# Kernel optimization log

Hardware: AMD Instinct MI355X
Metric: run time of the kernel (lower is better)

The kernel has to match this reference:

```python
"""Hybrid decoder trunk (YOCO-style dual path).

The first DEPTH//2 layers use RWKV-7 time mixing: a generalized delta rule with
data-dependent decay and a vector-valued state. After the last of these layers,
including its channel mixer, one shared K/V is projected from the RMS-normalised
residual stream. Every later layer uses sliding-window (128) grouped-query
attention with learned per-head sinks over that shared K/V, evaluated in banded
128-query blocks, with no positional encoding. Every layer is a Conformer-style
macaron: a half-step SwiGLU FFN, then the token mixer, then a second half-step
SwiGLU FFN. Each sub-layer is wrapped in a sandwich RMSNorm, and the post-norm
output is what gets added to the residual stream.

Inputs : x (BATCH, SEQ, D_MODEL) float32 plus learned parameters.
Output : (BATCH, SEQ, D_MODEL).
"""
import jax, jax.numpy as jnp
from jax import lax

D_MODEL = 1024
BATCH = 4
SEQ = 4096
DEPTH = 2

N_A_LAYERS = DEPTH // 2
N_B_LAYERS = DEPTH - N_A_LAYERS

D_FF = 2816
RMS_EPS = 1e-6

RWKV_HEAD = 64
RWKV_HEADS = D_MODEL // RWKV_HEAD
DECAY_LORA = 64
AAA_LORA = 64
GATE_LORA = 128
GN_EPS = 64e-5

ATT_HEAD = 64
Q_HEADS = D_MODEL // ATT_HEAD
KV_HEADS = 4
GROUP = Q_HEADS // KV_HEADS
WINDOW = 128
BLOCK = 128
KV_WIDTH = KV_HEADS * ATT_HEAD
MASK_VALUE = -1e30


def rms_norm(x, g):
    xf = x.astype(jnp.float32)
    y = xf * lax.rsqrt(jnp.mean(xf * xf, axis=-1, keepdims=True) + RMS_EPS)
    return (y * g.astype(jnp.float32)).astype(x.dtype)


def swiglu(x, w_in, w_out):
    gate, up = jnp.split(x @ w_in, 2, axis=-1)
    return (jax.nn.silu(gate) * up) @ w_out


def rwkv7_time_mix(x, mu, w_rkv, w_o, w0, w1, w2, a0, a1, a2, g1, g2,
                   k_k, k_a, r_k, gn_g, gn_b):
    """RWKV-7 time mixing. x: (B, T, C) -> (B, T, C)."""
    B, T, C = x.shape
    H, N = RWKV_HEADS, RWKV_HEAD
    f32 = jnp.float32
    x_prev = jnp.pad(x, ((0, 0), (1, 0), (0, 0)))[:, :-1]
    xx = x_prev - x
    xr, xw, xk, xv, xa, xg = [x + xx * mu[i] for i in range(6)]

    r = xr @ w_rkv[0]
    k = xk @ w_rkv[1]
    v = xv @ w_rkv[2]
    w = -jax.nn.softplus(-(w0 + jnp.tanh(xw @ w1) @ w2)) - 0.5
    decay = jnp.exp(-jnp.exp(w.astype(f32)))
    a = jax.nn.sigmoid(a0 + (xa @ a1) @ a2)
    g = jax.nn.sigmoid(xg @ g1) @ g2

    heads = lambda t: t.reshape(B, T, H, N).astype(f32)
    kk = heads(k * k_k)
    kk = kk / jnp.maximum(jnp.linalg.norm(kk, axis=-1, keepdims=True), 1e-12)
    k = k * (1.0 + (a - 1.0) * k_a)
    r_h, k_h, v_h, a_h, w_h = heads(r), heads(k), heads(v), heads(a), heads(decay)
    b_h = kk * a_h

    def step(S, inp):
        r_t, w_t, k_t, v_t, kk_t, b_t = inp
        sa = jnp.einsum('bhij,bhj->bhi', S, -kk_t)
        S = (S * w_t[:, :, None, :] + sa[..., None] * b_t[:, :, None, :]
             + v_t[..., None] * k_t[:, :, None, :])
        y = jnp.einsum('bhij,bhj->bhi', S, r_t)
        return S, y

    xs = tuple(jnp.moveaxis(t, 1, 0) for t in (r_h, w_h, k_h, v_h, kk, b_h))
    S0 = jnp.zeros((B, H, N, N), f32)
    _, y = lax.scan(step, S0, xs)
    y = jnp.moveaxis(y, 0, 1)

    mean = jnp.mean(y, axis=-1, keepdims=True)
    var = jnp.mean(jnp.square(y - mean), axis=-1, keepdims=True)
    y = ((y - mean) * lax.rsqrt(var + GN_EPS)).reshape(B, T, C)
    y = y * gn_g.astype(f32) + gn_b.astype(f32)
    bonus = jnp.sum(r_h * k_h * r_k.astype(f32), axis=-1, keepdims=True) * v_h
    y = (y + bonus.reshape(B, T, C)).astype(x.dtype)
    return (y * g) @ w_o


def swa_sinks(xq, k_sh, v_sh, w_q, b_q, w_o, b_o, sinks):
    """Causal sliding-window GQA with per-head sinks over shared K/V.
    xq: (B, T, C); k_sh, v_sh: (B, T, KV_HEADS, ATT_HEAD)."""
    B, T, _ = xq.shape
    NB = T // BLOCK
    q = (xq @ w_q + b_q).reshape(B, NB, BLOCK, KV_HEADS, GROUP, ATT_HEAD)

    def banded(t):
        t = t.reshape(B, NB, BLOCK, KV_HEADS, ATT_HEAD)
        prev = jnp.pad(t, ((0, 0), (1, 0), (0, 0), (0, 0), (0, 0)))[:, :-1]
        return jnp.concatenate([prev, t], axis=2)

    kb, vb = banded(k_sh), banded(v_sh)
    s = jnp.einsum('bnqkgd,bnskd->bnkgqs', q, kb).astype(jnp.float32) * (ATT_HEAD ** -0.5)
    blk = jnp.arange(NB)[:, None, None] * BLOCK
    q_pos = blk + jnp.arange(BLOCK)[None, :, None]
    k_pos = blk - BLOCK + jnp.arange(2 * BLOCK)[None, None, :]
    valid = (k_pos >= 0) & (k_pos <= q_pos) & (q_pos - k_pos < WINDOW)
    s = jnp.where(valid[None, :, None, None], s, MASK_VALUE)
    sink = jnp.broadcast_to(
        sinks.astype(jnp.float32).reshape(1, 1, KV_HEADS, GROUP, 1, 1), s.shape[:-1] + (1,))
    p = jax.nn.softmax(jnp.concatenate([s, sink], axis=-1), axis=-1)[..., :-1]
    o = jnp.einsum('bnkgqs,bnskd->bnqkgd', p.astype(vb.dtype), vb)
    o = o.reshape(B, T, Q_HEADS * ATT_HEAD)
    return o @ w_o + b_o


def setup_inputs(seed: int = 0) -> dict:
    key = jax.random.key(seed)
    ks = iter(jax.random.split(key, 32))
    D, NA, NBL = D_MODEL, N_A_LAYERS, N_B_LAYERS
    f32 = jnp.float32

    def nrm(shape, scale):
        return scale * jax.random.normal(next(ks), shape, f32)

    def uni(shape, lo, hi):
        return jax.random.uniform(next(ks), shape, f32, lo, hi)

    return {
        "x": nrm((BATCH, SEQ, D), 1.0),
        "norm_g": 1.0 + nrm((DEPTH, 6, D), 0.05),
        "ffn_w_in": nrm((DEPTH, 2, D, 2 * D_FF), D ** -0.5),
        "ffn_w_out": nrm((DEPTH, 2, D_FF, D), D_FF ** -0.5),
        "rwkv_mu": uni((NA, 6, D), 0.0, 1.0),
        "rwkv_w_rkv": nrm((NA, 3, D, D), D ** -0.5),
        "rwkv_w_o": nrm((NA, D, D), D ** -0.5),
        "rwkv_w0": uni((NA, D), -6.0, -1.0),
        "rwkv_w1": nrm((NA, D, DECAY_LORA), D ** -0.5),
        "rwkv_w2": nrm((NA, DECAY_LORA, D), 0.1 * DECAY_LORA ** -0.5),
        "rwkv_a0": nrm((NA, D), 0.1),
        "rwkv_a1": nrm((NA, D, AAA_LORA), D ** -0.5),
        "rwkv_a2": nrm((NA, AAA_LORA, D), 0.1 * AAA_LORA ** -0.5),
        "rwkv_g1": nrm((NA, D, GATE_LORA), D ** -0.5),
        "rwkv_g2": nrm((NA, GATE_LORA, D), GATE_LORA ** -0.5),
        "rwkv_k_k": 0.85 + nrm((NA, D), 0.05),
        "rwkv_k_a": 1.0 + nrm((NA, D), 0.05),
        "rwkv_r_k": nrm((NA, RWKV_HEADS, RWKV_HEAD), 0.1),
        "rwkv_gn_g": 1.0 + nrm((NA, D), 0.05),
        "rwkv_gn_b": nrm((NA, D), 0.02),
        "kv_norm_g": 1.0 + nrm((D,), 0.05),
        "w_kv": nrm((D, 2 * KV_WIDTH), D ** -0.5),
        "b_kv": nrm((2 * KV_WIDTH,), 0.02),
        "attn_w_q": nrm((NBL, D, Q_HEADS * ATT_HEAD), D ** -0.5),
        "attn_b_q": nrm((NBL, Q_HEADS * ATT_HEAD), 0.02),
        "attn_w_o": nrm((NBL, Q_HEADS * ATT_HEAD, D), (Q_HEADS * ATT_HEAD) ** -0.5),
        "attn_b_o": nrm((NBL, D), 0.02),
        "attn_sinks": nrm((NBL, Q_HEADS), 1.0),
    }


def reference(x, norm_g, ffn_w_in, ffn_w_out,
              rwkv_mu, rwkv_w_rkv, rwkv_w_o, rwkv_w0, rwkv_w1, rwkv_w2,
              rwkv_a0, rwkv_a1, rwkv_a2, rwkv_g1, rwkv_g2, rwkv_k_k, rwkv_k_a,
              rwkv_r_k, rwkv_gn_g, rwkv_gn_b,
              kv_norm_g, w_kv, b_kv,
              attn_w_q, attn_b_q, attn_w_o, attn_b_o, attn_sinks):
    B, T, _ = x.shape
    h = x
    k_sh = v_sh = None
    for layer in range(DEPTH):
        g = norm_g[layer]
        h = h + 0.5 * rms_norm(swiglu(rms_norm(h, g[0]), ffn_w_in[layer, 0], ffn_w_out[layer, 0]), g[1])
        u = rms_norm(h, g[2])
        if layer < N_A_LAYERS:
            i = layer
            m = rwkv7_time_mix(u, rwkv_mu[i], rwkv_w_rkv[i], rwkv_w_o[i], rwkv_w0[i],
                               rwkv_w1[i], rwkv_w2[i], rwkv_a0[i], rwkv_a1[i], rwkv_a2[i],
                               rwkv_g1[i], rwkv_g2[i], rwkv_k_k[i], rwkv_k_a[i],
                               rwkv_r_k[i], rwkv_gn_g[i], rwkv_gn_b[i])
        else:
            j = layer - N_A_LAYERS
            m = swa_sinks(u, k_sh, v_sh, attn_w_q[j], attn_b_q[j], attn_w_o[j],
                          attn_b_o[j], attn_sinks[j])
        h = h + rms_norm(m, g[3])
        h = h + 0.5 * rms_norm(swiglu(rms_norm(h, g[4]), ffn_w_in[layer, 1], ffn_w_out[layer, 1]), g[5])
        if layer == N_A_LAYERS - 1:
            kv = rms_norm(h, kv_norm_g) @ w_kv + b_kv
            k_sh = kv[..., :KV_WIDTH].reshape(B, T, KV_HEADS, ATT_HEAD)
            v_sh = kv[..., KV_WIDTH:].reshape(B, T, KV_HEADS, ATT_HEAD)
    return h
```

## Files before the change

kernel.hip:

```cpp
#include <hip/hip_runtime.h>
#include <hip/hip_cooperative_groups.h>
#include <cstdio>
#include <cstdint>
namespace cg = cooperative_groups;

#define LAS __attribute__((address_space(3)))
typedef unsigned short bf16_t;
typedef short bf16x8 __attribute__((ext_vector_type(8)));
typedef short bf16x4 __attribute__((ext_vector_type(4)));
typedef float f32x4 __attribute__((ext_vector_type(4)));
typedef float f32x2 __attribute__((ext_vector_type(2)));
typedef unsigned u32x4 __attribute__((ext_vector_type(4)));
typedef unsigned u32x2 __attribute__((ext_vector_type(2)));

constexpr int T_ = 4096, D_ = 1024, M_ = 16384, FF_ = 2816;
constexpr float RMS_EPS = 1e-6f, GN_EPS = 64e-5f;
constexpr float LOG2E = 1.4426950408889634f;
constexpr float QSCALE = 0.125f * LOG2E;
constexpr int NWAVES = 8, NTHR = 512;
constexpr int LDS_BYTES = 135168;

constexpr size_t MiB = 1u << 20;
constexpr size_t WS_WIN = 1 * MiB;
constexpr size_t WIN_STRIDE = 11 * MiB;
constexpr size_t WS_WOUT = 45 * MiB;
constexpr size_t WOUT_STRIDE = 5 * MiB + MiB / 2;
constexpr size_t WS_B3 = 67 * MiB;
constexpr size_t WS_LUP = 74 * MiB + MiB / 2;
constexpr size_t WS_RWO = 76 * MiB;
constexpr size_t WS_WKV = 78 * MiB;
constexpr size_t WS_WQ = 79 * MiB;
constexpr size_t WS_AWO = 81 * MiB;
constexpr size_t WS_F = 84 * MiB;
constexpr size_t WS_XN = 116 * MiB;
constexpr size_t WS_HID = 148 * MiB;
constexpr size_t WS_KB = 236 * MiB;
constexpr size_t WS_VT = 244 * MiB;
constexpr size_t WS_Q = 252 * MiB;
constexpr size_t WS_O = 284 * MiB;
constexpr size_t WS_X6 = 148 * MiB;
constexpr size_t WS_RKV = 244 * MiB;
constexpr size_t WS_LD = 340 * MiB;
constexpr size_t WS_DEC = 148 * MiB;
constexpr size_t WS_A = 180 * MiB;
constexpr size_t WS_G = 212 * MiB;
constexpr size_t WS_Y = 84 * MiB;
constexpr size_t WS_YG = 148 * MiB;
constexpr size_t WS_END = 352 * MiB;

__device__ __forceinline__ unsigned cvt_pk_bf16(float lo, float hi) { unsigned r; asm volatile("v_cvt_pk_bf16_f32 %0, %1, %2" : "=v"(r) : "v"(lo), "v"(hi)); return r; }
__device__ __forceinline__ float bf_lo(unsigned w) { return __builtin_bit_cast(float, w << 16); }
__device__ __forceinline__ float bf_hi(unsigned w) { return __builtin_bit_cast(float, w & 0xffff0000u); }
__device__ __forceinline__ f32x4 ld_bf4(const bf16_t* p) { const u32x2 w = *(const u32x2*)p; return (f32x4){bf_lo(w.x), bf_hi(w.x), bf_lo(w.y), bf_hi(w.y)}; }
__device__ __forceinline__ void st_bf4(bf16_t* p, f32x4 v) { u32x2 w; w.x = cvt_pk_bf16(v[0], v[1]); w.y = cvt_pk_bf16(v[2], v[3]); *(u32x2*)p = w; }
__device__ __forceinline__ void st_bf8(bf16_t* p, f32x4 v0, f32x4 v1) { u32x4 w; w.x = cvt_pk_bf16(v0[0], v0[1]); w.y = cvt_pk_bf16(v0[2], v0[3]); w.z = cvt_pk_bf16(v1[0], v1[1]); w.w = cvt_pk_bf16(v1[2], v1[3]); *(u32x4*)p = w; }
#define DPP_ADD(x, ctrl) x += __builtin_bit_cast(float, __builtin_amdgcn_update_dpp(0, __builtin_bit_cast(int, x), ctrl, 0xF, 0xF, true))
__device__ __forceinline__ float rowsum16(float x) { DPP_ADD(x, 0xB1); DPP_ADD(x, 0x4E); DPP_ADD(x, 0x141); DPP_ADD(x, 0x140); return x; }
__device__ __forceinline__ float rdlane(float x, int l) { return __builtin_bit_cast(float, __builtin_amdgcn_readlane(__builtin_bit_cast(int, x), l)); }
__device__ __forceinline__ float wave_sum(float v) { v = rowsum16(v); return (rdlane(v, 0) + rdlane(v, 16)) + (rdlane(v, 32) + rdlane(v, 48)); }
__device__ __forceinline__ float xlane(float x, int srclane) { return __builtin_bit_cast(float, __builtin_amdgcn_ds_bpermute(srclane << 2, __builtin_bit_cast(int, x))); }
__device__ __forceinline__ float fast_exp(float x) { return __builtin_amdgcn_exp2f(x * LOG2E); }
__device__ __forceinline__ float fast_sigmoid(float x) { return __builtin_amdgcn_rcpf(1.0f + fast_exp(-x)); }
__device__ __forceinline__ float fast_tanh(float x) { return 1.0f - 2.0f * __builtin_amdgcn_rcpf(fast_exp(2.0f * x) + 1.0f); }

enum { I_X = 0, I_NORMG, I_WIN, I_WOUT, I_MU, I_WRKV, I_RWO, I_W0, I_W1, I_W2, I_A0, I_A1, I_A2, I_G1, I_G2, I_KK, I_KA, I_RK, I_GNG, I_GNB, I_KVG, I_WKV, I_BKV, I_WQ, I_BQ, I_AWO, I_BO, I_SINK };
constexpr int PTAB_OFF = 131072;
__device__ __forceinline__ unsigned long long ldp(volatile LAS unsigned long long* t, int i) {
    const unsigned long long v = t[i];
    const unsigned lo = __builtin_amdgcn_readfirstlane((unsigned)v), hi = __builtin_amdgcn_readfirstlane((unsigned)(v >> 32));
    return ((unsigned long long)hi << 32) | lo;
}
#define INP(i) ((const float*)ldp(ptab, (i)))
#define WSP() ((unsigned char*)ldp(ptab, 29))
namespace pg8 {
constexpr int BM = 256, BK = 64, HALF = 128, HTB = HALF * BK * 2, STAGE_BYTES = 8 * HTB, NXCD = 8, WGM = 8;
__host__ __device__ __forceinline__ int lds_byte(int r, int c) { const int st = (r >> 4) * 2 + (c >> 5), rr = r & 15, cc = c & 31, ob = rr * 64 + cc * 2; return st * 1024 + (ob ^ (((ob >> 9) & 1) << 5)); }
__host__ __device__ __forceinline__ void stage_rc(int b, int& R, int& C) { const int st = b / 1024, sb = b % 1024, swz = sb ^ (((sb >> 9) & 1) << 5); R = (st >> 1) * 16 + swz / 64; C = (st & 1) * 32 + (swz % 64) / 2; }
__host__ __device__ __forceinline__ int perm32(int rho) { const int n = rho >> 4, i = rho & 15; return 8 * (i >> 2) + 4 * n + (i & 3); }

struct Unit { int pm, pn; };
struct Gemm { const bf16_t* A; const bf16_t* Bt; int M, N, K, lda; };

struct StaticOrder {
    int nM, nN, nwg, G, c;
    __device__ void init(int M, int N, int G_, int c_) { nM = M / BM; nN = N / BM; nwg = nM * nN; G = G_; c = c_; }
    __device__ bool next(int i, Unit& u) const {
        const long L = (long)i * G + c; if (L >= nwg) return false;
        int wgid = (int)L; { const int q = nwg / NXCD, r = nwg % NXCD, xcd = wgid % NXCD, off = wgid / NXCD; wgid = (xcd < r ? xcd * (q + 1) : r * (q + 1) + (xcd - r) * q) + off; }
        const int nig = WGM * nN, gid = wgid / nig, fm = gid * WGM, gsz = (nM - fm) < WGM ? (nM - fm) : WGM;
        u.pm = fm + ((wgid % nig) % gsz); u.pn = (wgid % nig) / gsz; return true;
    }
};

typedef f32x4 Acc[2][2][4][2];

template <class Job>
__device__ __forceinline__ void gemm_phase(LAS unsigned char* lds, const Gemm g, const StaticOrder& S, const Job& J) {
    int tid = threadIdx.x; asm volatile("" : "+v"(tid));
    const int wid = __builtin_amdgcn_readfirstlane(tid >> 6), lane = tid & 63, wr = wid >> 2, wc = wid & 3, fr = lane & 15, fq = lane >> 4;
    const int K = g.K, nt = K / BK;
    unsigned voffA[2], voffB[2];
#pragma unroll
    for (int i = 0; i < 2; ++i) { int R, C; stage_rc(tid * 16 + i * 8192, R, C); const int Rb = (R & ~31) + perm32(R & 31);
        voffA[i] = (unsigned)(R * g.lda + C) * 2u; voffB[i] = (unsigned)(Rb * K + C) * 2u; }
    const size_t kstep = (size_t)(BK * 2);
    const unsigned hstepA = (unsigned)(HALF * g.lda * 2), hstepB = (unsigned)(HALF * K * 2);
    const unsigned ldsw = (unsigned)wid * 1024u;
    const int aoff = lds_byte(wr * 64 + fr, fq * 8), boff = lds_byte(wc * 32 + fr, fq * 8);
#define PG8_SA(b, h) (((b) * 2 + (h)) * HTB)
#define PG8_SB(b, h) ((4 + (b) * 2 + (h)) * HTB)
#define PG8_STAGE(bufoff, gbase, voff) do { _Pragma("unroll") for (int _i = 0; _i < 2; ++_i) \
        __builtin_amdgcn_global_load_lds((const unsigned*)((const char*)(gbase) + (voff)[_i]), (LAS unsigned*)(lds + (bufoff) + ldsw + _i * 8192), 16, 0, 0); } while (0)
#define PG8_LDA(dst, b, h) do { _Pragma("unroll") for (int m = 0; m < 4; ++m) _Pragma("unroll") for (int k = 0; k < 2; ++k) dst[m][k] = *(const LAS bf16x8*)(lds + PG8_SA(b, h) + aoff + m * 2048 + k * 1024); } while (0)
#define PG8_LDB(dst, b, h) do { _Pragma("unroll") for (int n = 0; n < 2; ++n) _Pragma("unroll") for (int k = 0; k < 2; ++k) dst[n][k] = *(const LAS bf16x8*)(lds + PG8_SB(b, h) + boff + n * 2048 + k * 1024); } while (0)
#define PG8_MMA(ai, bj, At, Bt) do { __builtin_amdgcn_s_setprio(1); _Pragma("unroll") for (int m = 0; m < 4; ++m) _Pragma("unroll") for (int n = 0; n < 2; ++n) _Pragma("unroll") for (int k = 0; k < 2; ++k) \
        acc[ai][bj][m][n] = __builtin_amdgcn_mfma_f32_16x16x32_bf16(Bt[n][k], At[m][k], acc[ai][bj][m][n], 0, 0, 0); __builtin_amdgcn_s_setprio(0); } while (0)
#define PG8_WAIT_V(n) asm volatile("s_waitcnt vmcnt(" #n ")" ::: "memory")
#define PG8_WAIT_L(n) asm volatile("s_waitcnt lgkmcnt(" #n ")" ::: "memory")
#define PG8_BAR __builtin_amdgcn_s_barrier()
#define PG8_SCHED __builtin_amdgcn_sched_barrier(0)
    Unit cur, nxt; int ui = 0;
    if (!S.next(0, cur)) return;
    Acc acc;
#pragma unroll
    for (int a = 0; a < 2; ++a)
#pragma unroll
        for (int b = 0; b < 2; ++b)
#pragma unroll
            for (int m = 0; m < 4; ++m)
#pragma unroll
                for (int n = 0; n < 2; ++n) acc[a][b][m][n] = (f32x4){0.f, 0.f, 0.f, 0.f};
    bf16x8 At[4][2], B0[2][2], B1[2][2];
    const char* cA; const char* cB; J.ptrs(g, cur, cA, cB);
    PG8_STAGE(PG8_SB(0, 0), cB, voffB); PG8_STAGE(PG8_SB(0, 1), cB + hstepB, voffB); PG8_STAGE(PG8_SA(0, 0), cA, voffA); PG8_STAGE(PG8_SA(0, 1), cA + hstepA, voffA);
    if (wr == 1) PG8_BAR;
    PG8_WAIT_V(2); PG8_BAR;
    PG8_STAGE(PG8_SB(1, 0), cB + kstep, voffB); PG8_STAGE(PG8_SA(1, 0), cA + kstep, voffA); PG8_STAGE(PG8_SB(1, 1), cB + hstepB + kstep, voffB);
    PG8_WAIT_V(6); PG8_BAR;
    for (;;) {
        const bool has_next = S.next(ui + 1, nxt);
        const char* nA = cA; const char* nB = cB; if (has_next) J.ptrs(g, nxt, nA, nB);
        for (int t = 0; t < nt; t += 2) {
            const bool last = (t == nt - 2);
            const char* a1 = cA + (size_t)(t + 1) * kstep;
            const char* a2 = last ? nA : cA + (size_t)(t + 2) * kstep; const char* b2 = last ? nB : cB + (size_t)(t + 2) * kstep;
            const char* a3 = a2 + kstep; const char* b3 = b2 + kstep;
            PG8_LDB(B0, 0, 0); PG8_LDB(B1, 0, 1); PG8_SCHED; PG8_LDA(At, 0, 0); PG8_STAGE(PG8_SA(1, 1), a1 + hstepA, voffA);
            PG8_WAIT_V(8); PG8_WAIT_L(0); PG8_BAR; PG8_MMA(0, 0, At, B0); PG8_MMA(0, 1, At, B1); PG8_BAR; PG8_SCHED;
            PG8_LDA(At, 0, 1); PG8_STAGE(PG8_SB(0, 0), b2, voffB); PG8_STAGE(PG8_SB(0, 1), b2 + hstepB, voffB); PG8_STAGE(PG8_SA(0, 0), a2, voffA);
            PG8_WAIT_V(8); PG8_WAIT_L(0); PG8_BAR; PG8_MMA(1, 0, At, B0); PG8_MMA(1, 1, At, B1); PG8_BAR; PG8_SCHED;
            PG8_LDB(B0, 1, 0); PG8_LDB(B1, 1, 1); PG8_SCHED; PG8_LDA(At, 1, 0); PG8_STAGE(PG8_SA(0, 1), a2 + hstepA, voffA);
            PG8_WAIT_V(8); PG8_WAIT_L(0); PG8_BAR; PG8_MMA(0, 0, At, B0); PG8_MMA(0, 1, At, B1); PG8_BAR; PG8_SCHED;
            PG8_LDA(At, 1, 1); PG8_STAGE(PG8_SB(1, 0), b3, voffB); PG8_STAGE(PG8_SB(1, 1), b3 + hstepB, voffB); PG8_STAGE(PG8_SA(1, 0), a3, voffA);
            PG8_WAIT_V(8); PG8_WAIT_L(0); PG8_BAR; PG8_MMA(1, 0, At, B0); PG8_MMA(1, 1, At, B1); PG8_BAR; PG8_SCHED;
        }
        if (wr == 0) PG8_BAR;
        { int t2 = threadIdx.x; asm volatile("" : "+v"(t2));
          const int w2 = __builtin_amdgcn_readfirstlane(t2 >> 6), l2 = t2 & 63; J.epi(acc, cur, w2 >> 2, w2 & 3, l2 & 15, l2 >> 4); }
        if (!has_next) break;
#pragma unroll
        for (int a = 0; a < 2; ++a)
#pragma unroll
            for (int b = 0; b < 2; ++b)
#pragma unroll
                for (int m = 0; m < 4; ++m)
#pragma unroll
                    for (int n = 0; n < 2; ++n) acc[a][b][m][n] = (f32x4){0.f, 0.f, 0.f, 0.f};
        cur = nxt; cA = nA; cB = nB; ++ui;
        if (wr == 1) PG8_BAR;
    }
    PG8_WAIT_V(0);
    PG8_BAR;
#undef PG8_SA
#undef PG8_SB
#undef PG8_STAGE
#undef PG8_LDA
#undef PG8_LDB
#undef PG8_MMA
#undef PG8_WAIT_V
#undef PG8_WAIT_L
#undef PG8_BAR
#undef PG8_SCHED
}

__device__ __forceinline__ void epi_store_bf16(const Acc& acc, bf16_t* O, int ldc, int row0, int col0, const float* cbias  , float scale) {
    f32x4 bv[2][2];
#pragma unroll
    for (int bj = 0; bj < 2; ++bj)
#pragma unroll
        for (int n = 0; n < 2; ++n) bv[bj][n] = cbias ? *(const f32x4*)(cbias + bj * HALF + 4 * n) : (f32x4){0.f, 0.f, 0.f, 0.f};
#pragma unroll
    for (int ai = 0; ai < 2; ++ai)
#pragma unroll
        for (int m = 0; m < 4; ++m) { bf16_t* rowp = O + (size_t)(row0 + ai * HALF + m * 16) * ldc + col0;
#pragma unroll
            for (int bj = 0; bj < 2; ++bj) st_bf8(rowp + bj * HALF, (acc[ai][bj][m][0] + bv[bj][0]) * scale, (acc[ai][bj][m][1] + bv[bj][1]) * scale); }
}
__device__ __forceinline__ void epi_swiglu(const Acc& acc, bf16_t* H, int row0, int hcol0) {
#pragma unroll
    for (int ai = 0; ai < 2; ++ai)
#pragma unroll
        for (int m = 0; m < 4; ++m) { bf16_t* rowp = H + (size_t)(row0 + ai * HALF + m * 16) * FF_ + hcol0;
            f32x4 h[2];
#pragma unroll
            for (int n = 0; n < 2; ++n)
#pragma unroll
                for (int i = 0; i < 4; ++i) { const float gt = acc[ai][0][m][n][i], up = acc[ai][1][m][n][i]; h[n][i] = gt * fast_sigmoid(gt) * up; }
            st_bf8(rowp, h[0], h[1]); }
}

typedef volatile LAS unsigned long long* PTab;
__device__ __forceinline__ void std_ptrs(const Gemm& g, const Unit& u, const char*& a, const char*& b) {
    a = (const char*)g.A + (size_t)u.pm * BM * g.lda * 2; b = (const char*)g.Bt + (size_t)u.pn * BM * g.K * 2; }
struct JobStd {
    PTab ptab; unsigned o_off; int bias_idx; float scale;
    __device__ __forceinline__ void ptrs(const Gemm& g, const Unit& u, const char*& a, const char*& b) const { std_ptrs(g, u, a, b); }
    __device__ __forceinline__ void epi(const Acc& acc, const Unit& u, int wr, int wc, int fr, int fq) const {
        const int col0 = u.pn * BM + wc * 32 + 8 * fq;
        epi_store_bf16(acc, (bf16_t*)(WSP() + o_off), 1024, u.pm * BM + wr * 64 + fr, col0, bias_idx >= 0 ? INP(bias_idx) + col0 : nullptr, scale); }
};
struct JobSwi {
    PTab ptab;
    __device__ __forceinline__ void ptrs(const Gemm& g, const Unit& u, const char*& a, const char*& b) const { std_ptrs(g, u, a, b); }
    __device__ __forceinline__ void epi(const Acc& acc, const Unit& u, int wr, int wc, int fr, int fq) const {
        epi_swiglu(acc, (bf16_t*)(WSP() + WS_HID), u.pm * BM + wr * 64 + fr, 128 * u.pn + wc * 32 + 8 * fq); }
};
struct JobG3 {
    PTab ptab; int rowbase;
    __device__ __forceinline__ void ptrs(const Gemm& g, const Unit& u, const char*& a, const char*& b) const {
        const int blk = u.pn < 12 ? (u.pn >> 2) : (u.pn - 9);
        a = (const char*)g.A + (size_t)u.pm * BM * g.lda * 2 + (size_t)blk * 2048; b = (const char*)g.Bt + (size_t)u.pn * BM * g.K * 2; }
    __device__ __forceinline__ void epi(const Acc& acc, const Unit& u, int wr, int wc, int fr, int fq) const {
        const int row0 = rowbase + u.pm * BM + wr * 64 + fr;
        if (u.pn < 12) { epi_store_bf16(acc, (bf16_t*)(WSP() + WS_RKV), 3072, row0, u.pn * BM + wc * 32 + 8 * fq, nullptr, 1.0f); return; }
        const int kind = u.pn - 12;
        if (kind < 2 && wc >= 2) return;
        bf16_t* LD = (bf16_t*)(WSP() + WS_LD);
        const int dcol = (kind == 0 ? 0 : (kind == 1 ? 64 : 128)) + wc * 32 + 8 * fq;
#pragma unroll
        for (int ai = 0; ai < 2; ++ai)
#pragma unroll
            for (int m = 0; m < 4; ++m) { f32x4 v[2];
#pragma unroll
                for (int n = 0; n < 2; ++n)
#pragma unroll
                    for (int i = 0; i < 4; ++i) { const float x = acc[ai][0][m][n][i]; v[n][i] = kind == 0 ? fast_tanh(x) : (kind == 1 ? x : fast_sigmoid(x)); }
                st_bf8(LD + (size_t)(row0 + ai * HALF + m * 16) * 256 + dcol, v[0], v[1]); }
    }
};
struct JobG4 {
    PTab ptab;
    __device__ __forceinline__ void ptrs(const Gemm& g, const Unit& u, const char*& a, const char*& b) const { std_ptrs(g, u, a, b); }
    __device__ __forceinline__ void epi(const Acc& acc, const Unit& u, int wr, int wc, int fr, int fq) const {
        const int kind = u.pn >> 2, row0 = u.pm * BM + wr * 64 + fr, col0 = (u.pn & 3) * BM + wc * 32 + 8 * fq;
        unsigned char* ws = WSP();
        if (kind == 2) { epi_store_bf16(acc, (bf16_t*)(ws + WS_G), 1024, row0, col0, nullptr, 1.0f); return; }
        const float* bsrc = kind == 0 ? INP(I_W0) : INP(I_A0); bf16_t* O = (bf16_t*)(ws + (kind == 0 ? WS_DEC : WS_A));
        f32x4 bv[2][2];
#pragma unroll
        for (int bj = 0; bj < 2; ++bj)
#pragma unroll
            for (int n = 0; n < 2; ++n) bv[bj][n] = *(const f32x4*)(bsrc + col0 + bj * HALF + 4 * n);
#pragma unroll
        for (int ai = 0; ai < 2; ++ai)
#pragma unroll
            for (int m = 0; m < 4; ++m)
#pragma unroll
                for (int bj = 0; bj < 2; ++bj) { f32x4 v[2];
#pragma unroll
                    for (int n = 0; n < 2; ++n)
#pragma unroll
                        for (int i = 0; i < 4; ++i) { const float z = acc[ai][bj][m][n][i] + bv[bj][n][i];
                            if (kind == 0) { const float x = -z; const float sp = fmaxf(x, 0.f) + __logf(1.0f + fast_exp(-fabsf(x))); v[n][i] = -fast_exp(-sp - 0.5f); }
                            else v[n][i] = fast_sigmoid(z); }
                    st_bf8(O + (size_t)(row0 + ai * HALF + m * 16) * 1024 + col0 + bj * HALF, v[0], v[1]); }
    }
};
struct JobG8 {
    PTab ptab;
    __device__ __forceinline__ void ptrs(const Gemm& g, const Unit& u, const char*& a, const char*& b) const {
        const char* xa = (const char*)g.A + (size_t)u.pm * BM * g.lda * 2; const char* ws = (const char*)WSP();
        if (u.pn == 1) { a = ws + WS_WKV + (size_t)256 * 1024 * 2; b = xa; }
        else { a = xa; b = u.pn == 0 ? ws + WS_WKV : ws + WS_WIN + 2 * WIN_STRIDE + (size_t)(u.pn - 2) * BM * g.K * 2; } }
    __device__ __forceinline__ void epi(const Acc& acc, const Unit& u, int wr, int wc, int fr, int fq) const {
        const int row0 = u.pm * BM + wr * 64 + fr; unsigned char* ws = WSP();
        if (u.pn >= 2) { epi_swiglu(acc, (bf16_t*)(ws + WS_HID), row0, 128 * (u.pn - 2) + wc * 32 + 8 * fq); return; }
        const float* bkv = INP(I_BKV);
        if (u.pn == 0) { const int col0 = wc * 32 + 8 * fq; epi_store_bf16(acc, (bf16_t*)(ws + WS_KB), 256, row0, col0, bkv + col0, 1.0f); return; }
        bf16_t* VT = (bf16_t*)(ws + WS_VT);
        const int r0 = wr * 64 + fr, c0 = u.pm * BM + wc * 32 + 8 * fq;
#pragma unroll
        for (int ai = 0; ai < 2; ++ai)
#pragma unroll
            for (int m = 0; m < 4; ++m) { const int r = r0 + ai * HALF + m * 16; const float bb = bkv[256 + r];
#pragma unroll
                for (int bj = 0; bj < 2; ++bj) st_bf8(VT + (size_t)r * M_ + c0 + bj * HALF, acc[ai][bj][m][0] + bb, acc[ai][bj][m][1] + bb); }
    }
};
}

struct Args { const float* in[28]; float* out; unsigned char* ws; int stop; int pad; };

__device__ __forceinline__ void tr_item(const float* W, int N, int k0, int n0, bf16_t* dst  , int ldk, const float* gain  , LAS float* scr, int lane) {
    float v[32];
    const float* src = W + (size_t)(k0 + (lane >> 5)) * N + n0 + (lane & 31);
#pragma unroll
    for (int i = 0; i < 32; ++i) v[i] = src[(size_t)(2 * i) * N];
#pragma unroll
    for (int i = 0; i < 32; ++i) scr[(2 * i + (lane >> 5)) * 33 + (lane & 31)] = v[i];
    asm volatile("s_waitcnt lgkmcnt(0)" ::: "memory");
    const int c = lane & 7;
    f32x4 g0 = (f32x4){1.f, 1.f, 1.f, 1.f}, g1 = g0;
    if (gain) { g0 = *(const f32x4*)(gain + 8 * c); g1 = *(const f32x4*)(gain + 8 * c + 4); }
#pragma unroll
    for (int j = 0; j < 4; ++j) { const int n = (lane >> 3) + 8 * j; const LAS float* s = scr + (8 * c) * 33 + n;
        u32x4 o; o.x = cvt_pk_bf16(s[0 * 33] * g0[0], s[1 * 33] * g0[1]); o.y = cvt_pk_bf16(s[2 * 33] * g0[2], s[3 * 33] * g0[3]);
        o.z = cvt_pk_bf16(s[4 * 33] * g1[0], s[5 * 33] * g1[1]); o.w = cvt_pk_bf16(s[6 * 33] * g1[2], s[7 * 33] * g1[3]);
        *(u32x4*)(dst + (size_t)n * ldk + 8 * c) = o; }
    asm volatile("s_waitcnt lgkmcnt(0)" ::: "memory");
}

__device__ __forceinline__ float sumsq4(const f32x4 (&v)[4]) { float s = 0.f;
#pragma unroll
    for (int j = 0; j < 4; ++j) s += (v[j][0] * v[j][0] + v[j][1] * v[j][1]) + (v[j][2] * v[j][2] + v[j][3] * v[j][3]);
    return s; }

__device__ __forceinline__ void run_phase(const int ph, volatile LAS unsigned long long* ptab0, LAS unsigned char* lds, const bool dry = false) {
    {
        int tid = threadIdx.x; asm volatile("" : "+v"(tid));
        volatile LAS unsigned long long* ptab = ptab0; asm volatile("" : "+s"(ptab));
        int G = gridDim.x, bx = blockIdx.x; asm volatile("" : "+s"(G), "+s"(bx));
        const int lane = tid & 63, wave = __builtin_amdgcn_readfirstlane(tid >> 6);
        const int vcu = (G % 8 == 0) ? (bx % 8) * (G / 8) + bx / 8 : bx;
        const int gw = vcu * NWAVES + wave, NGW = G * NWAVES;
        unsigned char* ws = (unsigned char*)ldp(ptab, 29);
        float* HA = (float*)ldp(ptab, 28);
        const float* normg = INP(I_NORMG);
        bf16_t* F = (bf16_t*)(ws + WS_F); bf16_t* XN = (bf16_t*)(ws + WS_XN); bf16_t* HID = (bf16_t*)(ws + WS_HID);
        if (ph == 0) {
            LAS float* scr = (LAS float*)(lds + wave * 16384);
            constexpr int NITEMS = 20480;
            for (int it = gw; it < NITEMS; it += NGW) {
                int r = it; const float* W; int N; bf16_t* dst; int ldk; const float* gain = nullptr; int mode = 0;
                if (r < 11264) { const int f = r / 2816; r -= f * 2816; W = INP(I_WIN) + (size_t)f * 1024 * 5632; N = 5632; dst = (bf16_t*)(ws + WS_WIN + f * WIN_STRIDE); ldk = 1024; mode = 1;
                    gain = normg + ((f >> 1) * 6 + ((f & 1) ? 4 : 0)) * 1024; }
                else if ((r -= 11264) < 5632) { const int f = r / 1408; r -= f * 1408; W = INP(I_WOUT) + (size_t)f * 2816 * 1024; N = 1024; dst = (bf16_t*)(ws + WS_WOUT + f * WOUT_STRIDE); ldk = 2816; }
                else if ((r -= 5632) < 1536) { const int c = r / 512; r -= c * 512; W = INP(I_WRKV) + (size_t)c * 1024 * 1024; N = 1024; dst = (bf16_t*)(ws + WS_B3) + (size_t)c * 1024 * 1024; ldk = 1024; }
                else if ((r -= 1536) < 32) { W = INP(I_W1); N = 64; dst = (bf16_t*)(ws + WS_B3) + (size_t)3072 * 1024; ldk = 1024; }
                else if ((r -= 32) < 32) { W = INP(I_A1); N = 64; dst = (bf16_t*)(ws + WS_B3) + (size_t)3328 * 1024; ldk = 1024; }
                else if ((r -= 32) < 64) { W = INP(I_G1); N = 128; dst = (bf16_t*)(ws + WS_B3) + (size_t)3584 * 1024; ldk = 1024; }
                else if ((r -= 64) < 32) { W = INP(I_W2); N = 1024; dst = (bf16_t*)(ws + WS_LUP); ldk = 256; }
                else if ((r -= 32) < 32) { W = INP(I_A2); N = 1024; dst = (bf16_t*)(ws + WS_LUP) + (size_t)1024 * 256 + 64; ldk = 256; }
                else if ((r -= 32) < 64) { W = INP(I_G2); N = 1024; dst = (bf16_t*)(ws + WS_LUP) + (size_t)2048 * 256 + 128; ldk = 256; }
                else if ((r -= 64) < 512) { W = INP(I_RWO); N = 1024; dst = (bf16_t*)(ws + WS_RWO); ldk = 1024; }
                else if ((r -= 512) < 256) { W = INP(I_WKV); N = 512; dst = (bf16_t*)(ws + WS_WKV); ldk = 1024; gain = INP(I_KVG); }
                else if ((r -= 256) < 512) { W = INP(I_WQ); N = 1024; dst = (bf16_t*)(ws + WS_WQ); ldk = 1024; gain = normg + (6 + 2) * 1024; }
                else { r -= 512; W = INP(I_AWO); N = 1024; dst = (bf16_t*)(ws + WS_AWO); ldk = 1024; }
                const int nblk = N / 32, kb = r / nblk, nb = r % nblk, k0 = 64 * kb, n0 = 32 * nb;
                int drow = n0;
                if (mode == 1) drow = n0 < FF_ ? (n0 >> 7) * 256 + (n0 & 127) : ((n0 - FF_) >> 7) * 256 + 128 + ((n0 - FF_) & 127);
                tr_item(W, N, k0, n0, dst + (size_t)drow * ldk + k0, ldk, gain ? gain + k0 : nullptr, scr, lane);
            }
            const float* x = INP(I_X);
            for (int row = gw; row < M_; row += NGW) {
                f32x4 v[4];
#pragma unroll
                for (int j = 0; j < 4; ++j) v[j] = *(const f32x4*)(x + (size_t)row * D_ + 4 * lane + 256 * j);
                const float rs = rsqrtf(wave_sum(sumsq4(v)) * (1.0f / D_) + RMS_EPS);
#pragma unroll
                for (int j = 0; j < 4; ++j) st_bf4(XN + (size_t)row * D_ + 4 * lane + 256 * j, v[j] * rs);
            }
        }
        else if (ph == 1 || ph == 12 || ph == 22) {
            const int f = ph == 1 ? 0 : (ph == 12 ? 1 : 3);
            pg8::Gemm g{XN, (const bf16_t*)(ws + WS_WIN + f * WIN_STRIDE), M_, 2 * FF_, D_, D_};
            pg8::StaticOrder S; S.init(M_, 2 * FF_, G, bx);
            pg8::JobSwi J{ptab};
            pg8::gemm_phase<pg8::JobSwi>(lds, g, S, J);
        }
        else if (ph == 2 || ph == 13 || ph == 16 || ph == 23 || ph == 10 || ph == 18 || ph == 20) {
            pg8::Gemm g; pg8::JobStd J;
            if (ph == 10) { g = pg8::Gemm{(const bf16_t*)(ws + WS_YG), (const bf16_t*)(ws + WS_RWO), M_, D_, D_, D_}; J = pg8::JobStd{ptab, (unsigned)WS_F, -1, 1.0f}; }
            else if (ph == 18) { g = pg8::Gemm{XN, (const bf16_t*)(ws + WS_WQ), M_, D_, D_, D_}; J = pg8::JobStd{ptab, (unsigned)WS_Q, I_BQ, QSCALE}; }
            else if (ph == 20) { g = pg8::Gemm{(const bf16_t*)(ws + WS_O), (const bf16_t*)(ws + WS_AWO), M_, D_, D_, D_}; J = pg8::JobStd{ptab, (unsigned)WS_F, I_BO, 1.0f}; }
            else { const int f = ph == 2 ? 0 : (ph == 13 ? 1 : (ph == 16 ? 2 : 3));
                g = pg8::Gemm{HID, (const bf16_t*)(ws + WS_WOUT + f * WOUT_STRIDE), M_, D_, FF_, FF_}; J = pg8::JobStd{ptab, (unsigned)WS_F, -1, 1.0f}; }
            pg8::StaticOrder S; S.init(M_, D_, G, bx);
            pg8::gemm_phase<pg8::JobStd>(lds, g, S, J);
        }
        else if (ph == 3 || ph == 5) {
            const int hb = ph == 3 ? 0 : 1;
            LAS float* mus = (LAS float*)lds;
            for (int e = tid; e < 6 * 1024; e += NTHR) { const int c = e >> 10; const int src = c == 0 ? 0 : (c == 1 ? 2 : (c == 2 ? 3 : (c == 3 ? 1 : c))); mus[e] = INP(I_MU)[src * 1024 + (e & 1023)]; }
            __syncthreads();
            const float* x = INP(I_X); bf16_t* X6 = (bf16_t*)(ws + WS_X6);
            f32x4 g1[4], g2[4];
#pragma unroll
            for (int j = 0; j < 4; ++j) { g1[j] = *(const f32x4*)(normg + 1 * 1024 + 4 * lane + 256 * j) * (dry ? 0.0f : 0.5f); g2[j] = *(const f32x4*)(normg + 2 * 1024 + 4 * lane + 256 * j); }
            const int r0 = 8192 * hb + 4 * gw;
            f32x4 up[4];
#pragma unroll
            for (int j = 0; j < 4; ++j) up[j] = (f32x4){0.f, 0.f, 0.f, 0.f};
            for (int rr = ((r0 & (T_ - 1)) ? -1 : 0); rr < 4; ++rr) {
                const int row = r0 + rr;
                f32x4 fv[4], h[4];
#pragma unroll
                for (int j = 0; j < 4; ++j) { fv[j] = ld_bf4(F + (size_t)row * D_ + 4 * lane + 256 * j); h[j] = *(const f32x4*)(x + (size_t)row * D_ + 4 * lane + 256 * j); }
                const float rs1 = rsqrtf(wave_sum(sumsq4(fv)) * (1.0f / D_) + RMS_EPS);
#pragma unroll
                for (int j = 0; j < 4; ++j) h[j] = h[j] + fv[j] * rs1 * g1[j];
                const float rs2 = rsqrtf(wave_sum(sumsq4(h)) * (1.0f / D_) + RMS_EPS);
                if (rr >= 0) {
#pragma unroll
                    for (int j = 0; j < 4; ++j) *(f32x4*)(HA + (size_t)row * D_ + 4 * lane + 256 * j) = h[j];
                }
#pragma unroll
                for (int j = 0; j < 4; ++j) { const f32x4 u = h[j] * rs2 * g2[j];
                    if (rr >= 0) { const f32x4 xx = up[j] - u; bf16_t* dstp = X6 + (size_t)(row - 8192 * hb) * 6144 + 4 * lane + 256 * j;
#pragma unroll
                        for (int c = 0; c < 6; ++c) st_bf4(dstp + c * 1024, u + xx * *(const LAS f32x4*)(mus + c * 1024 + 4 * lane + 256 * j)); }
                    up[j] = u; }
            }
        }
        else if (ph == 4 || ph == 6) {
            const int hb = ph == 4 ? 0 : 1;
            pg8::Gemm g{(const bf16_t*)(ws + WS_X6), (const bf16_t*)(ws + WS_B3), 8192, 3840, D_, 6144};
            pg8::StaticOrder S; S.init(8192, 3840, G, bx);
            pg8::JobG3 J{ptab, 8192 * hb};
            pg8::gemm_phase<pg8::JobG3>(lds, g, S, J);
        }
        else if (ph == 7) {
            pg8::Gemm g{(const bf16_t*)(ws + WS_LD), (const bf16_t*)(ws + WS_LUP), M_, 3072, 256, 256};
            pg8::StaticOrder S; S.init(M_, 3072, G, bx);
            pg8::JobG4 J{ptab};
            pg8::gemm_phase<pg8::JobG4>(lds, g, S, J);
        }
        else if (ph == 8) {
            constexpr int TC = 32, NCH = T_ / TC;
            constexpr int BUFB = TC * 1280 + TC * 64 + TC * 64;
            const int bh = vcu >> 2, rq = vcu & 3, bb = bh >> 4, hh = bh & 15;
            const bf16_t* RKV = (const bf16_t*)(ws + WS_RKV); const bf16_t* DEC = (const bf16_t*)(ws + WS_DEC); const bf16_t* Aa = (const bf16_t*)(ws + WS_A);
            float* Y = (float*)(ws + WS_Y);
            const size_t rowbase = (size_t)bb * T_;
            if (vcu < 256) {
            if (wave < 4) {
                const int ri = lane >> 4, j4 = lane & 15;
                float S0 = 0.f, S1 = 0.f, S2 = 0.f, S3 = 0.f;
                __syncthreads();
                for (int ci = 0; ci < NCH; ++ci) {
                    const LAS unsigned char* buf = lds + (ci & 1) * BUFB;
                    const LAS float* vb = (const LAS float*)(buf + TC * 1280) + wave * 4 + ri;
                    LAS float* yb = (LAS float*)(buf + TC * 1280 + TC * 64) + wave * 4 + ri;
#pragma unroll 8
                    for (int s = 0; s < TC; ++s) {
                        const LAS unsigned char* p = buf + s * 1280 + j4 * 16;
                        const f32x4 nk = *(const LAS f32x4*)(p), w = *(const LAS f32x4*)(p + 256), b = *(const LAS f32x4*)(p + 512), k = *(const LAS f32x4*)(p + 768), r = *(const LAS f32x4*)(p + 1024);
                        const float v = vb[s * 16];
                        float sa = (S0 * nk[0] + S1 * nk[1]) + (S2 * nk[2] + S3 * nk[3]);
                        sa = rowsum16(sa);
                        S0 = S0 * w[0] + (sa * b[0] + v * k[0]); S1 = S1 * w[1] + (sa * b[1] + v * k[1]);
                        S2 = S2 * w[2] + (sa * b[2] + v * k[2]); S3 = S3 * w[3] + (sa * b[3] + v * k[3]);
                        float y = (S0 * r[0] + S1 * r[1]) + (S2 * r[2] + S3 * r[3]);
                        y = rowsum16(y);
                        if (j4 == 0) yb[s * 16] = y;
                    }
                    __syncthreads();
                }
            } else {
                const int lw = wave - 4, ss = lane >> 4, j4 = lane & 15;
                const f32x4 kk4 = *(const f32x4*)(INP(I_KK) + hh * 64 + 4 * j4), ka4 = *(const f32x4*)(INP(I_KA) + hh * 64 + 4 * j4);
                const int e = lw * 128 + lane * 2, es = e >> 4, ei = e & 15;
                for (int ci = -1; ci < NCH; ++ci) {
                    if (ci > 0) {
                        const LAS unsigned char* buf = lds + ((ci - 1) & 1) * BUFB;
                        const f32x2 yv = *(const LAS f32x2*)(buf + TC * 1280 + TC * 64 + (es * 16 + ei) * 4);
                        *(f32x2*)(Y + (rowbase + (size_t)(ci - 1) * TC + es) * D_ + hh * 64 + rq * 16 + ei) = yv;
                    }
                    if (ci + 1 < NCH) {
                        LAS unsigned char* buf = lds + ((ci + 1) & 1) * BUFB;
                        const size_t t0 = rowbase + (size_t)(ci + 1) * TC;
#pragma unroll
                        for (int it = 0; it < 2; ++it) {
                            const int s = lw * 8 + it * 4 + ss; const size_t row = t0 + s;
                            const f32x4 r4 = ld_bf4(RKV + row * 3072 + hh * 64 + 4 * j4), k4 = ld_bf4(RKV + row * 3072 + 1024 + hh * 64 + 4 * j4);
                            const f32x4 a4 = ld_bf4(Aa + row * D_ + hh * 64 + 4 * j4), d4 = ld_bf4(DEC + row * D_ + hh * 64 + 4 * j4);
                            const f32x4 kk = k4 * kk4;
                            float q = (kk[0] * kk[0] + kk[1] * kk[1]) + (kk[2] * kk[2] + kk[3] * kk[3]);
                            q = rowsum16(q);
                            const float inv = 1.0f / fmaxf(sqrtf(q), 1e-12f);
                            const f32x4 kn = kk * inv;
                            f32x4 wv; wv[0] = fast_exp(d4[0]); wv[1] = fast_exp(d4[1]); wv[2] = fast_exp(d4[2]); wv[3] = fast_exp(d4[3]);
                            LAS unsigned char* p = buf + s * 1280 + j4 * 16;
                            *(LAS f32x4*)(p) = -kn; *(LAS f32x4*)(p + 256) = wv; *(LAS f32x4*)(p + 512) = kn * a4;
                            *(LAS f32x4*)(p + 768) = k4 * (1.0f + (a4 - 1.0f) * ka4); *(LAS f32x4*)(p + 1024) = r4;
                        }
                        const unsigned vv = *(const unsigned*)(RKV + (t0 + es) * 3072 + 2048 + hh * 64 + rq * 16 + ei);
                        *(LAS f32x2*)(buf + TC * 1280 + (es * 16 + ei) * 4) = (f32x2){bf_lo(vv), bf_hi(vv)};
                    }
                    __syncthreads();
                }
                {
                    const LAS unsigned char* buf = lds + ((NCH - 1) & 1) * BUFB;
                    const f32x2 yv = *(const LAS f32x2*)(buf + TC * 1280 + TC * 64 + (es * 16 + ei) * 4);
                    *(f32x2*)(Y + (rowbase + (size_t)(NCH - 1) * TC + es) * D_ + hh * 64 + rq * 16 + ei) = yv;
                }
            }
            }
        }
        else if (ph == 9) {
            const bf16_t* RKV = (const bf16_t*)(ws + WS_RKV); const bf16_t* Aa = (const bf16_t*)(ws + WS_A); const bf16_t* Gg = (const bf16_t*)(ws + WS_G);
            const float* Y = (const float*)(ws + WS_Y); bf16_t* YG = (bf16_t*)(ws + WS_YG);
            for (int row = gw; row < M_; row += NGW) {
#pragma unroll
                for (int j = 0; j < 4; ++j) {
                    const int col = 4 * lane + 256 * j;
                    const f32x4 y = *(const f32x4*)(Y + (size_t)row * D_ + col);
                    const f32x4 r4 = ld_bf4(RKV + (size_t)row * 3072 + col), k4 = ld_bf4(RKV + (size_t)row * 3072 + 1024 + col), v4 = ld_bf4(RKV + (size_t)row * 3072 + 2048 + col);
                    const f32x4 a4 = ld_bf4(Aa + (size_t)row * D_ + col), g4 = ld_bf4(Gg + (size_t)row * D_ + col);
                    const f32x4 ka = *(const f32x4*)(INP(I_KA) + col), rk = *(const f32x4*)(INP(I_RK) + col);
                    const f32x4 gg = *(const f32x4*)(INP(I_GNG) + col), gb = *(const f32x4*)(INP(I_GNB) + col);
                    const float mean = rowsum16((y[0] + y[1]) + (y[2] + y[3])) * (1.0f / 64.0f);
                    const f32x4 dy = y - mean;
                    const float var = rowsum16((dy[0] * dy[0] + dy[1] * dy[1]) + (dy[2] * dy[2] + dy[3] * dy[3])) * (1.0f / 64.0f);
                    const float rstd = rsqrtf(var + GN_EPS);
                    const f32x4 kp = k4 * (1.0f + (a4 - 1.0f) * ka);
                    const f32x4 t = r4 * kp * rk;
                    const float bon = rowsum16((t[0] + t[1]) + (t[2] + t[3]));
                    st_bf4(YG + (size_t)row * D_ + col, (dy * rstd * gg + gb + v4 * bon) * g4);
                }
            }
        }
        else if (ph == 11 || ph == 14 || ph == 17 || ph == 21 || ph == 24) {
            const int gi = ph == 11 ? 3 : (ph == 14 ? 5 : (ph == 17 ? 7 : (ph == 21 ? 9 : 11)));
            const float c = dry ? 0.0f : ((ph == 11 || ph == 21) ? 1.0f : 0.5f);
            const bool want_xn = ph != 24;
            f32x4 ga[4];
#pragma unroll
            for (int j = 0; j < 4; ++j) ga[j] = *(const f32x4*)(normg + gi * 1024 + 4 * lane + 256 * j) * c;
            for (int row = gw; row < M_; row += NGW) {
                f32x4 fv[4], h[4];
#pragma unroll
                for (int j = 0; j < 4; ++j) { fv[j] = ld_bf4(F + (size_t)row * D_ + 4 * lane + 256 * j); h[j] = *(const f32x4*)(HA + (size_t)row * D_ + 4 * lane + 256 * j); }
                const float rs1 = rsqrtf(wave_sum(sumsq4(fv)) * (1.0f / D_) + RMS_EPS);
#pragma unroll
                for (int j = 0; j < 4; ++j) { h[j] = h[j] + fv[j] * rs1 * ga[j]; *(f32x4*)(HA + (size_t)row * D_ + 4 * lane + 256 * j) = h[j]; }
                if (want_xn) {
                    const float rs2 = rsqrtf(wave_sum(sumsq4(h)) * (1.0f / D_) + RMS_EPS);
#pragma unroll
                    for (int j = 0; j < 4; ++j) st_bf4(XN + (size_t)row * D_ + 4 * lane + 256 * j, h[j] * rs2);
                }
            }
        }
        else if (ph == 15) {
            pg8::Gemm g{XN, nullptr, M_, 2 * FF_ + 512, D_, D_};
            pg8::StaticOrder S; S.init(M_, 2 * FF_ + 512, G, bx);
            pg8::JobG8 J{ptab};
            pg8::gemm_phase<pg8::JobG8>(lds, g, S, J);
        }
        else if (ph == 19) {
            const bf16_t* Q = (const bf16_t*)(ws + WS_Q); const bf16_t* KB = (const bf16_t*)(ws + WS_KB); const bf16_t* VT = (const bf16_t*)(ws + WS_VT); bf16_t* O = (bf16_t*)(ws + WS_O);
            LAS bf16_t* Ks = (LAS bf16_t*)lds;
            LAS bf16_t* Vs = (LAS bf16_t*)(lds + 36864);
            const int fr = lane & 15, fq = lane >> 4;
            for (int unit = vcu; unit < 512; unit += G) {
                const int nb = unit & 31, kvh = (unit >> 5) & 3, bb = unit >> 7;
                const size_t rowbase = (size_t)bb * T_; const int t0 = 128 * (nb - 1);
                __syncthreads();
#pragma unroll
                for (int i = 0; i < 4; ++i) { const int c = tid + NTHR * i; const int key = c >> 3, part = c & 7;
                    u32x4 v = (u32x4){0u, 0u, 0u, 0u};
                    if (nb > 0 || key >= 128) v = *(const u32x4*)(KB + (rowbase + t0 + key) * 256 + kvh * 64 + part * 8);
                    *(LAS u32x4*)(Ks + key * 72 + part * 8) = v; }
#pragma unroll
                for (int i = 0; i < 4; ++i) { const int c = tid + NTHR * i; const int d = c >> 5, part = c & 31;
                    u32x4 v = (u32x4){0u, 0u, 0u, 0u};
                    if (nb > 0 || part >= 16) v = *(const u32x4*)(VT + (size_t)(kvh * 64 + d) * M_ + rowbase + t0 + part * 8);
                    *(LAS u32x4*)(Vs + d * 264 + part * 8) = v; }
                __syncthreads();
                const int gi = wave >> 1, qh = wave & 1, hq = kvh * 4 + gi;
                const float sink = INP(I_SINK)[hq] * LOG2E;
                for (int qt = 0; qt < 4; ++qt) {
                    const int qo = 64 * qh + 16 * qt, kt0 = qo >> 4;
                    const size_t qrow = rowbase + 128 * nb + qo + fr;
                    bf16x8 bq[2];
#pragma unroll
                    for (int ks = 0; ks < 2; ++ks) bq[ks] = *(const bf16x8*)(Q + qrow * D_ + hq * 64 + 32 * ks + 8 * fq);
                    f32x4 sc[9];
#pragma unroll
                    for (int i = 0; i < 9; ++i) { sc[i] = (f32x4){0.f, 0.f, 0.f, 0.f};
#pragma unroll
                        for (int ks = 0; ks < 2; ++ks) { const bf16x8 ka = *(const LAS bf16x8*)(Ks + (16 * (kt0 + i) + fr) * 72 + 32 * ks + 8 * fq);
                            sc[i] = __builtin_amdgcn_mfma_f32_16x16x32_bf16(ka, bq[ks], sc[i], 0, 0, 0); } }
                    const int qw = 128 + qo + fr;
                    float mx = sink;
#pragma unroll
                    for (int i = 0; i < 9; ++i)
#pragma unroll
                        for (int r = 0; r < 4; ++r) { const int kw = 16 * (kt0 + i) + 4 * fq + r; const bool ok = (kw <= qw) && (qw - kw < 128) && (nb > 0 || kw >= 128);
                            sc[i][r] = ok ? sc[i][r] : -1e30f; mx = fmaxf(mx, sc[i][r]); }
                    mx = fmaxf(mx, xlane(mx, lane ^ 16)); mx = fmaxf(mx, xlane(mx, lane ^ 32));
                    float ls = 0.f; bf16x4 pb[9];
#pragma unroll
                    for (int i = 0; i < 9; ++i) { f32x4 p;
#pragma unroll
                        for (int r = 0; r < 4; ++r) { p[r] = __builtin_amdgcn_exp2f(sc[i][r] - mx); ls += p[r]; }
                        u32x2 w; w.x = cvt_pk_bf16(p[0], p[1]); w.y = cvt_pk_bf16(p[2], p[3]); pb[i] = __builtin_bit_cast(bf16x4, w); }
                    ls += xlane(ls, lane ^ 16); ls += xlane(ls, lane ^ 32);
                    ls += __builtin_amdgcn_exp2f(sink - mx);
                    const float inv = 1.0f / ls;
#pragma unroll
                    for (int dt = 0; dt < 4; ++dt) { f32x4 o = (f32x4){0.f, 0.f, 0.f, 0.f};
#pragma unroll
                        for (int i = 0; i < 9; ++i) { const bf16x4 va = *(const LAS bf16x4*)(Vs + (16 * dt + fr) * 264 + 16 * (kt0 + i) + 4 * fq);
                            o = __builtin_amdgcn_mfma_f32_16x16x16bf16_1k(va, pb[i], o, 0, 0, 0); }
                        st_bf4(O + qrow * D_ + hq * 64 + 16 * dt + 4 * fq, o * inv); }
                }
            }
        }
    }
}
__global__ void __launch_bounds__(NTHR, 2) fwd_kernel(Args args) {
    extern __shared__ __attribute__((aligned(16))) unsigned char lds_raw[];
    cg::grid_group grid = cg::this_grid();
    LAS unsigned char* lds = (LAS unsigned char*)lds_raw;
    const int tid0 = threadIdx.x;
    volatile LAS unsigned long long* ptab0 = (volatile LAS unsigned long long*)(lds + PTAB_OFF);
    { volatile LAS unsigned long long* ptab = ptab0;
    if (tid0 == 0) {
#pragma unroll
        for (int i = 0; i < 28; ++i) ptab[i] = (unsigned long long)args.in[i];
        ptab[28] = (unsigned long long)args.out; ptab[29] = (unsigned long long)args.ws; ptab[30] = (unsigned long long)args.stop;
    }
    __syncthreads(); }
    const int nph = (int)ldp(ptab0, 30);
#ifndef PROBE_MASK
#define PROBE_MASK 0x0u
#endif
#ifndef PROBE_SYNC
#define PROBE_SYNC 0
#endif
#define RP(k) if (nph <= (k)) return; if (PROBE_SYNC) grid.sync(); if ((PROBE_MASK >> (k)) & 1u) { run_phase((k), ptab0, lds, true); grid.sync(); } run_phase((k), ptab0, lds); if (nph > (k) + 1) grid.sync();
    RP(0) RP(1) RP(2) RP(3) RP(4) RP(5) RP(6) RP(7) RP(8) RP(9) RP(10) RP(11) RP(12) RP(13) RP(14) RP(15) RP(16) RP(17) RP(18) RP(19) RP(20) RP(21) RP(22) RP(23) RP(24)
#undef RP
}

extern "C" void kernel_launch(void* const* d_in, const int* in_sizes, int n_in, void* d_out, int out_size, void* d_ws, size_t ws_size, hipStream_t stream) {
    static int grid = 0;
    if (grid == 0) {
        if (n_in != 28 || out_size != M_ * D_ || ws_size < WS_END) { fprintf(stderr, "kernel_launch: unexpected problem (n_in %d out %d ws %zu)\n", n_in, out_size, ws_size); grid = -1; return; }
        int dev = 0, cus = 0, per_cu = 0;
        (void)hipGetDevice(&dev); (void)hipDeviceGetAttribute(&cus, hipDeviceAttributeMultiprocessorCount, dev);
        if (hipFuncSetAttribute((const void*)fwd_kernel, hipFuncAttributeMaxDynamicSharedMemorySize, LDS_BYTES) != hipSuccess) { fprintf(stderr, "kernel_launch: hipFuncSetAttribute failed\n"); grid = -1; return; }
        if (hipOccupancyMaxActiveBlocksPerMultiprocessor(&per_cu, (const void*)fwd_kernel, NTHR, LDS_BYTES) != hipSuccess || per_cu < 1) { fprintf(stderr, "kernel_launch: occupancy query says %d\n", per_cu); per_cu = 1; }
        (void)hipGetLastError();
        grid = cus * 1;
        if (grid > 256) grid = 256;
    }
    if (grid < 0) return;
    (void)hipMemsetAsync((char*)d_ws + WS_B3 + (size_t)3072 * 1024 * 2, 0, (size_t)768 * 1024 * 2, stream);
    (void)hipMemsetAsync((char*)d_ws + WS_LUP, 0, (size_t)3072 * 256 * 2, stream);
    Args a{};
    for (int i = 0; i < 28; ++i) a.in[i] = (const float*)d_in[i];
    a.out = (float*)d_out; a.ws = (unsigned char*)d_ws; a.stop = 25; a.pad = 0;
    void* kargs[] = {&a};
    hipError_t e = hipLaunchCooperativeKernel((const void*)fwd_kernel, dim3(grid), dim3(NTHR), kargs, LDS_BYTES, stream);
    if (e != hipSuccess) fprintf(stderr, "kernel_launch: cooperative launch failed: %s (grid %d)\n", hipGetErrorString(e), grid);
}
```

Measured before the change: 2.804 ms.

## Replace cooperative grid.sync with hierarchical per-XCD atomic barrier

Adds a two-level software grid barrier. Blocks first count in per-XCD counters, then one leader per XCD joins a top-level counter, and generation words release the waiters. It replaces every cooperative-groups grid.sync between the roughly two dozen phases. The goal is lower barrier latency by keeping most atomic traffic inside each XCD. In exchange it needs an extra memset of the first 64 KiB of workspace per launch. Its spin loops have timeout escapes that could silently break synchronization if a block stalls.

```diff
diff --git a/kernel.hip b/kernel.hip
--- a/kernel.hip
+++ b/kernel.hip
@@ -324,6 +324,67 @@
 #pragma unroll
     for (int j = 0; j < 4; ++j) s += (v[j][0] * v[j][0] + v[j][1] * v[j][1]) + (v[j][2] * v[j][2] + v[j][3] * v[j][3]);
     return s; }
+
+
+#define XB_TMO      128
+#define XB_XCNT(j)  (256  + 64 * (j))
+#define XB_XSUB(j)  (1280 + 64 * (j))
+#define XB_XGEN(j)  (2304 + 64 * (j))
+#define XB_TOP      3328
+#define XB_TOPGEN   3392
+#define XB_SPIN_CAP (1u << 20)
+__device__ __forceinline__ unsigned xb_ld(unsigned* p)              { return __hip_atomic_load(p, __ATOMIC_RELAXED, __HIP_MEMORY_SCOPE_AGENT); }
+__device__ __forceinline__ unsigned xb_add(unsigned* p, unsigned v) { return __hip_atomic_fetch_add(p, v, __ATOMIC_RELAXED, __HIP_MEMORY_SCOPE_AGENT); }
+__device__ __forceinline__ unsigned xb_xcc_id() { return (unsigned)__builtin_amdgcn_s_getreg((3 << 11) | 20) & 0xFu; }
+#define XB_SPIN(cond, bar) do { unsigned _sp = 0; while (cond) { __builtin_amdgcn_s_sleep(1); \
+    if ((++_sp & 255u) == 0u) { if (xb_ld(&(bar)[XB_TMO])) break; if (_sp > XB_SPIN_CAP) { atomicAdd(&(bar)[XB_TMO], 1u); break; } } } } while (0)
+struct XcdBarrier { unsigned* bar; unsigned x; volatile LAS unsigned* st; };
+__device__ __forceinline__ XcdBarrier xcd_barrier_post(unsigned* bar, volatile LAS unsigned* st) {
+    XcdBarrier b; b.bar = bar; b.x = xb_xcc_id(); b.st = st;
+    if (threadIdx.x == 0) (void)xb_add(&bar[XB_XCNT(b.x)], 1u);
+    return b;
+}
+__device__ __forceinline__ void xcd_barrier_complete(unsigned* bar, unsigned x, unsigned& nloc, unsigned& nx) {
+    const unsigned G = gridDim.x * gridDim.y * gridDim.z;
+    unsigned sum, cnt, mine, sp = 0u;
+    for (;;) {
+        sum = 0u; cnt = 0u; mine = 0u;
+#pragma unroll
+        for (unsigned j = 0; j < 16; ++j) { const unsigned c = xb_ld(&bar[XB_XCNT(j)]); sum += c; cnt += (c > 0u) ? 1u : 0u; mine = (j == x) ? c : mine; }
+        if (sum == G) break;
+        __builtin_amdgcn_s_sleep(1);
+        if ((++sp & 255u) == 0u) { if (xb_ld(&bar[XB_TMO])) break; if (sp > XB_SPIN_CAP) { atomicAdd(&bar[XB_TMO], 1u); break; } }
+    }
+    nloc = mine > 0u ? mine : 1u; nx = cnt > 0u ? cnt : 1u;
+}
+__device__ __forceinline__ void xcd_barrier(const XcdBarrier& b) {
+    asm volatile("s_waitcnt vmcnt(0)" ::: "memory");
+    __syncthreads();
+    if (threadIdx.x == 0) {
+        unsigned* bar = b.bar;
+        __builtin_amdgcn_s_waitcnt(0);
+        unsigned nloc = b.st[0], nx = b.st[1];
+        if (nloc == 0u) { xcd_barrier_complete(bar, b.x, nloc, nx); b.st[0] = nloc; b.st[1] = nx; }
+        const unsigned old = xb_add(&bar[XB_XSUB(b.x)], 1u);
+        const unsigned gen = old / nloc;
+        if (old + 1u == (gen + 1u) * nloc) {
+            __builtin_amdgcn_fence(__ATOMIC_RELEASE, "agent");
+            asm volatile("s_waitcnt vmcnt(0)" ::: "memory");
+            const unsigned og = xb_add(&bar[XB_TOP], 1u);
+            const unsigned tg = og / nx;
+            if (og + 1u == (tg + 1u) * nx) xb_add(&bar[XB_TOPGEN], 1u);
+            else XB_SPIN(xb_ld(&bar[XB_TOPGEN]) == tg, bar);
+            __builtin_amdgcn_fence(__ATOMIC_ACQUIRE, "agent");
+            xb_add(&bar[XB_XGEN(b.x)], 1u);
+            asm volatile("s_waitcnt vmcnt(0)" ::: "memory");
+        } else {
+            XB_SPIN(xb_ld(&bar[XB_XGEN(b.x)]) == gen, bar);
+            __builtin_amdgcn_fence(__ATOMIC_ACQUIRE, "agent");
+            asm volatile("s_waitcnt vmcnt(0)" ::: "memory");
+        }
+    }
+    __syncthreads();
+}
 
 __device__ __forceinline__ void run_phase(const int ph, volatile LAS unsigned long long* ptab0, LAS unsigned char* lds, const bool dry = false) {
     {
@@ -631,15 +692,19 @@
         for (int i = 0; i < 28; ++i) ptab[i] = (unsigned long long)args.in[i];
         ptab[28] = (unsigned long long)args.out; ptab[29] = (unsigned long long)args.ws; ptab[30] = (unsigned long long)args.stop;
     }
+    if (tid0 < 2) ((volatile LAS unsigned*)(lds + PTAB_OFF + 512))[tid0] = 0u;
     __syncthreads(); }
     const int nph = (int)ldp(ptab0, 30);
+    const XcdBarrier xbar = xcd_barrier_post((unsigned*)args.ws, (volatile LAS unsigned*)(lds + PTAB_OFF + 512));
+    if (nph > 1000) grid.sync();
+#define GSYNC() do { XcdBarrier xb_; xb_.bar = (unsigned*)ldp(ptab0, 29); xb_.x = xb_xcc_id(); xb_.st = (volatile LAS unsigned*)(lds + PTAB_OFF + 512); xcd_barrier(xb_); } while (0)
 #ifndef PROBE_MASK
 #define PROBE_MASK 0x0u
 #endif
 #ifndef PROBE_SYNC
 #define PROBE_SYNC 0
 #endif
-#define RP(k) if (nph <= (k)) return; if (PROBE_SYNC) grid.sync(); if ((PROBE_MASK >> (k)) & 1u) { run_phase((k), ptab0, lds, true); grid.sync(); } run_phase((k), ptab0, lds); if (nph > (k) + 1) grid.sync();
+#define RP(k) if (nph <= (k)) return; if (PROBE_SYNC) GSYNC(); if ((PROBE_MASK >> (k)) & 1u) { run_phase((k), ptab0, lds, true); GSYNC(); } run_phase((k), ptab0, lds); if (nph > (k) + 1) GSYNC();
     RP(0) RP(1) RP(2) RP(3) RP(4) RP(5) RP(6) RP(7) RP(8) RP(9) RP(10) RP(11) RP(12) RP(13) RP(14) RP(15) RP(16) RP(17) RP(18) RP(19) RP(20) RP(21) RP(22) RP(23) RP(24)
 #undef RP
 }
@@ -657,6 +722,7 @@
         if (grid > 256) grid = 256;
     }
     if (grid < 0) return;
+    (void)hipMemsetAsync(d_ws, 0, 65536, stream);
     (void)hipMemsetAsync((char*)d_ws + WS_B3 + (size_t)3072 * 1024 * 2, 0, (size_t)768 * 1024 * 2, stream);
     (void)hipMemsetAsync((char*)d_ws + WS_LUP, 0, (size_t)3072 * 256 * 2, stream);
     Args a{};
```

After: 2.262 ms. -19.3%, faster.
